# Kernel optimization log

Hardware: AMD Instinct MI355X
Metric: run time of the kernel (lower is better)

Reference implementation:

```python
"""One inference step of a hybrid diffusion / flow-matching backbone (4 interleaved layers).

Layer i uses token mixer (i mod 2): even layers = multi-head latent attention (low-rank
compressed KV, decoupled 2-D axial rotary key), odd layers = chunked gMLP spatial-gating
mixer. Each branch carries a Mamba-style SiLU gate path that multiplies the branch output
before its output projection. adaLN-style pre-RMSNorm modulation: shift/scale/gate from
SiLU(c) (latent) or SiLU(c_ctx) (context) through the per-layer linear map. Final RMSNorm.

Inputs:
  x_prompt  (BATCH, SEQ, D_MODEL)                         context tokens of new requests
  x_sample  (DEC_BATCH, DEC_SEQ, D_MODEL)                 noisy latent tokens (grid, GRID_W=64)
  cache_ckv (DEC_BATCH, N_ATTN_LAYERS, PAST_LEN, KV_RANK) cached normalised compressed KV of context
  cache_kpe (DEC_BATCH, N_ATTN_LAYERS, PAST_LEN, QK_ROPE) cached decoupled rotary key of context (no position)
  c         (DEC_BATCH, D_MODEL)                          conditioning vector of denoising requests
  c_ctx     (D_MODEL,)                                    learned context modulation vector
  + weights
Outputs (tuple):
  y_prompt  (BATCH, SEQ, D_MODEL)
  y_sample  (DEC_BATCH, DEC_SEQ, D_MODEL)
  new_ckv   (BATCH, N_ATTN_LAYERS, SEQ, KV_RANK)
  new_kpe   (BATCH, N_ATTN_LAYERS, SEQ, QK_ROPE)
"""
import jax, jax.numpy as jnp
from jax import lax

D_MODEL = 1024
BATCH = 32
SEQ = 256
DEPTH = 4
DEC_BATCH = 2
DEC_SEQ = 2048
PAST_LEN = 512

GRID_W = 64
N_MIXERS = 2
N_ATTN_LAYERS = (DEPTH + 1) // 2
N_CHUNK_LAYERS = DEPTH // 2
N_HEADS = 8
Q_RANK = 512
KV_RANK = 256
QK_NOPE = 128
QK_ROPE = 64
QK_DIM = QK_NOPE + QK_ROPE
V_DIM = 128
ATTN_WIDTH = N_HEADS * V_DIM
ATTN_IN = Q_RANK + KV_RANK + QK_ROPE + ATTN_WIDTH
AXIS_ROPE = QK_ROPE // 2
ROPE_THETA = 10000.0
Q_BLOCK = 128
CHUNK = 128
MLP_GROUPS = 8
MLP_WIDTH = 2 * D_MODEL
MLP_IN = 3 * MLP_WIDTH
EPS = 1e-6


def rmsnorm(x, g):
    xf = x.astype(jnp.float32)
    y = xf * lax.rsqrt(jnp.mean(xf * xf, axis=-1, keepdims=True) + EPS)
    return y.astype(x.dtype) * g


def layernorm(x, g, b):
    xf = x.astype(jnp.float32)
    mu = jnp.mean(xf, axis=-1, keepdims=True)
    var = jnp.mean(jnp.square(xf - mu), axis=-1, keepdims=True)
    y = (xf - mu) * lax.rsqrt(var + EPS)
    return y.astype(x.dtype) * g + b


def modulation(cond, w_mod, b_mod):
    m = (jax.nn.silu(cond) @ w_mod + b_mod).reshape(-1, 1, 3 * D_MODEL)
    return m[..., :D_MODEL], m[..., D_MODEL:2 * D_MODEL], m[..., 2 * D_MODEL:]


def axial_rope_tables(n_tokens, dtype):
    rows = n_tokens // GRID_W
    row = jnp.repeat(jnp.arange(rows, dtype=jnp.float32), GRID_W)
    col = jnp.tile(jnp.arange(GRID_W, dtype=jnp.float32), rows)
    inv = 1.0 / (ROPE_THETA ** (jnp.arange(0, AXIS_ROPE, 2, dtype=jnp.float32) / AXIS_ROPE))
    ang = jnp.concatenate([row[:, None] * inv, col[:, None] * inv], axis=-1)
    return jnp.cos(ang).astype(dtype), jnp.sin(ang).astype(dtype)


def _rotate(xa, ca, sa):
    half = xa.shape[-1] // 2
    x1, x2 = xa[..., :half], xa[..., half:]
    return jnp.concatenate([x1 * ca - x2 * sa, x1 * sa + x2 * ca], axis=-1)


def apply_axial_rope(x, cos, sin):
    h = AXIS_ROPE // 2
    xr, xc = x[..., :AXIS_ROPE], x[..., AXIS_ROPE:]
    return jnp.concatenate([_rotate(xr, cos[..., :h], sin[..., :h]),
                            _rotate(xc, cos[..., h:], sin[..., h:])], axis=-1)


def block_attention(q, k, v):
    b, tq, h, dqk = q.shape
    nb = tq // Q_BLOCK
    scale = dqk ** -0.5
    qb = q.reshape(b, nb, Q_BLOCK, h, dqk).swapaxes(0, 1)

    def one_block(qi):
        s = jnp.einsum('bqhd,bkhd->bhqk', qi, k).astype(jnp.float32) * scale
        p = jax.nn.softmax(s, axis=-1).astype(v.dtype)
        return jnp.einsum('bhqk,bkhd->bqhd', p, v)

    out = lax.map(one_block, qb)
    return out.swapaxes(0, 1).reshape(b, tq, h, v.shape[-1])


def mla_project(h, w_in, q_norm_g, kv_norm_g, w_uq):
    b, t, _ = h.shape
    proj = h @ w_in
    c_q = proj[..., :Q_RANK]
    c_kv = proj[..., Q_RANK:Q_RANK + KV_RANK]
    k_pe = proj[..., Q_RANK + KV_RANK:Q_RANK + KV_RANK + QK_ROPE]
    z = proj[..., Q_RANK + KV_RANK + QK_ROPE:]
    q = (rmsnorm(c_q, q_norm_g) @ w_uq).reshape(b, t, N_HEADS, QK_DIM)
    return q, rmsnorm(c_kv, kv_norm_g), k_pe, z


def mla_keys_values(ckv, k_pe, w_ukv):
    b, t, _ = ckv.shape
    kv = (ckv @ w_ukv).reshape(b, t, N_HEADS, QK_NOPE + V_DIM)
    k_nope, v = kv[..., :QK_NOPE], kv[..., QK_NOPE:]
    k_rope = jnp.broadcast_to(k_pe[:, :, None, :], (b, t, N_HEADS, QK_ROPE))
    return jnp.concatenate([k_nope, k_rope], axis=-1), v


def gated_out(o, z, w_o):
    return (o * jax.nn.silu(z)) @ w_o


def chunk_mlp(h, w_in, v_g, v_b, w_s, b_s, w_o):
    b, t, _ = h.shape
    proj = h @ w_in
    uv = jax.nn.gelu(proj[..., :2 * MLP_WIDTH])
    z = proj[..., 2 * MLP_WIDTH:]
    u, v = uv[..., :MLP_WIDTH], uv[..., MLP_WIDTH:]
    v = layernorm(v, v_g, v_b).reshape(b, t // CHUNK, CHUNK, MLP_GROUPS, MLP_WIDTH // MLP_GROUPS)
    s = jnp.einsum('gpq,bcqgd->bcpgd', w_s, v) + b_s.T[:, :, None]
    return gated_out(u * s.reshape(b, t, MLP_WIDTH), z, w_o)


def setup_inputs(seed: int = 0) -> dict:
    key = jax.random.key(seed)
    ks = jax.random.split(key, 24)
    f32 = jnp.float32
    nrm = lambda k, shape, s: jax.random.normal(k, shape, f32) * s
    gain = lambda k, shape: 1.0 + 0.02 * jax.random.normal(k, shape, f32)
    D = D_MODEL
    return {
        'x_prompt': nrm(ks[0], (BATCH, SEQ, D), 1.0),
        'x_sample': nrm(ks[1], (DEC_BATCH, DEC_SEQ, D), 1.0),
        'cache_ckv': nrm(ks[2], (DEC_BATCH, N_ATTN_LAYERS, PAST_LEN, KV_RANK), 1.0),
        'cache_kpe': nrm(ks[3], (DEC_BATCH, N_ATTN_LAYERS, PAST_LEN, QK_ROPE), 1.0),
        'c': nrm(ks[4], (DEC_BATCH, D), 1.0),
        'c_ctx': nrm(ks[5], (D,), 1.0),
        'norm_g': gain(ks[6], (DEPTH, D)),
        'w_mod': nrm(ks[7], (DEPTH, D, 3 * D), 0.5 * D ** -0.5),
        'b_mod': nrm(ks[8], (DEPTH, 3 * D), 0.02),
        'attn_w_in': nrm(ks[9], (N_ATTN_LAYERS, D, ATTN_IN), D ** -0.5),
        'attn_q_norm_g': gain(ks[10], (N_ATTN_LAYERS, Q_RANK)),
        'attn_kv_norm_g': gain(ks[11], (N_ATTN_LAYERS, KV_RANK)),
        'attn_w_uq': nrm(ks[12], (N_ATTN_LAYERS, Q_RANK, N_HEADS * QK_DIM), Q_RANK ** -0.5),
        'attn_w_ukv': nrm(ks[13], (N_ATTN_LAYERS, KV_RANK, N_HEADS * (QK_NOPE + V_DIM)), KV_RANK ** -0.5),
        'attn_w_o': nrm(ks[14], (N_ATTN_LAYERS, ATTN_WIDTH, D), ATTN_WIDTH ** -0.5),
        'mlp_w_in': nrm(ks[15], (N_CHUNK_LAYERS, D, MLP_IN), D ** -0.5),
        'mlp_v_norm_g': gain(ks[16], (N_CHUNK_LAYERS, MLP_WIDTH)),
        'mlp_v_norm_b': nrm(ks[17], (N_CHUNK_LAYERS, MLP_WIDTH), 0.02),
        'mlp_w_s': nrm(ks[18], (N_CHUNK_LAYERS, MLP_GROUPS, CHUNK, CHUNK), CHUNK ** -0.5),
        'mlp_b_s': 1.0 + nrm(ks[19], (N_CHUNK_LAYERS, MLP_GROUPS, CHUNK), 0.02),
        'mlp_w_o': nrm(ks[20], (N_CHUNK_LAYERS, MLP_WIDTH, D), MLP_WIDTH ** -0.5),
        'final_norm_g': gain(ks[21], (D,)),
    }


def reference(x_prompt, x_sample, cache_ckv, cache_kpe, c, c_ctx, norm_g, w_mod, b_mod,
              attn_w_in, attn_q_norm_g, attn_kv_norm_g, attn_w_uq, attn_w_ukv, attn_w_o,
              mlp_w_in, mlp_v_norm_g, mlp_v_norm_b, mlp_w_s, mlp_b_s, mlp_w_o, final_norm_g):
    t_lat = x_sample.shape[1]
    cos, sin = axial_rope_tables(t_lat, x_sample.dtype)
    xc, xl = x_prompt, x_sample
    ckv_out, kpe_out = [], []
    for layer in range(DEPTH):
        sh_c, sc_c, g_c = modulation(c_ctx, w_mod[layer], b_mod[layer])
        sh_l, sc_l, g_l = modulation(c, w_mod[layer], b_mod[layer])
        hc = rmsnorm(xc, norm_g[layer]) * (1.0 + sc_c) + sh_c
        hl = rmsnorm(xl, norm_g[layer]) * (1.0 + sc_l) + sh_l
        if layer % N_MIXERS == 0:
            a = layer // N_MIXERS
            q_c, ckv_c, kpe_c, z_c = mla_project(hc, attn_w_in[a], attn_q_norm_g[a], attn_kv_norm_g[a], attn_w_uq[a])
            k_c, v_c = mla_keys_values(ckv_c, kpe_c, attn_w_ukv[a])
            o_c = block_attention(q_c, k_c, v_c).reshape(hc.shape[0], hc.shape[1], ATTN_WIDTH)
            mix_c = gated_out(o_c, z_c, attn_w_o[a])
            ckv_out.append(ckv_c)
            kpe_out.append(kpe_c)
            q_l, ckv_l, kpe_l, z_l = mla_project(hl, attn_w_in[a], attn_q_norm_g[a], attn_kv_norm_g[a], attn_w_uq[a])
            q_l = jnp.concatenate([q_l[..., :QK_NOPE],
                                   apply_axial_rope(q_l[..., QK_NOPE:], cos[:, None, :], sin[:, None, :])], axis=-1)
            kpe_l = apply_axial_rope(kpe_l, cos, sin)
            k_l, v_l = mla_keys_values(ckv_l, kpe_l, attn_w_ukv[a])
            k_p, v_p = mla_keys_values(cache_ckv[:, a], cache_kpe[:, a], attn_w_ukv[a])
            o_l = block_attention(q_l, jnp.concatenate([k_p, k_l], axis=1),
                                  jnp.concatenate([v_p, v_l], axis=1)).reshape(hl.shape[0], t_lat, ATTN_WIDTH)
            mix_l = gated_out(o_l, z_l, attn_w_o[a])
        else:
            m = layer // N_MIXERS
            mix_c = chunk_mlp(hc, mlp_w_in[m], mlp_v_norm_g[m], mlp_v_norm_b[m], mlp_w_s[m], mlp_b_s[m], mlp_w_o[m])
            mix_l = chunk_mlp(hl, mlp_w_in[m], mlp_v_norm_g[m], mlp_v_norm_b[m], mlp_w_s[m], mlp_b_s[m], mlp_w_o[m])
        xc = xc + g_c * mix_c
        xl = xl + g_l * mix_l
    y_prompt = rmsnorm(xc, final_norm_g)
    y_sample = rmsnorm(xl, final_norm_g)
    new_ckv = jnp.stack(ckv_out, axis=1)
    new_kpe = jnp.stack(kpe_out, axis=1)
    return (y_prompt, y_sample, new_ckv, new_kpe)
```

## Files before the change

### kernel.hip

```cpp
#include <hip/hip_runtime.h>
#include <hip/hip_cooperative_groups.h>
#include <stdint.h>
#include <cstdio>
namespace cg = cooperative_groups;

typedef __attribute__((ext_vector_type(8))) short bf16x8;
typedef __attribute__((ext_vector_type(16))) float f32x16;
typedef unsigned short bf16_t;

#define DEV __device__ __forceinline__

constexpr int D = 1024;
constexpr int T = 12288;
constexpr int TC = 8192;
constexpr int KT = 13312;
constexpr float EPS = 1e-6f;

constexpr size_t SZ_WIN_A = (size_t)2 * 1920 * 1024 * 2;
constexpr size_t SZ_WUQ = (size_t)2 * 1536 * 512 * 2;
constexpr size_t SZ_WUKV = (size_t)2 * 2 * 2048 * 256 * 2;
constexpr size_t SZ_WO_A = (size_t)2 * 1024 * 1024 * 2;
constexpr size_t SZ_WIN_M = (size_t)2 * 6144 * 1024 * 2;
constexpr size_t SZ_WO_M = (size_t)2 * 1024 * 2048 * 2;
constexpr size_t SZ_WS = (size_t)2 * 8 * 128 * 128 * 2;
// ... 450 lines not shown
        }
      }
#pragma unroll
      for (int g = 0; g < 3; g++) {
        red[(w * 3 + g) * 128 + lane * 2] = a0[g];
        red[(w * 3 + g) * 128 + lane * 2 + 1] = a1[g];
      }
      __syncthreads();
      for (int i = tid; i < 384; i += 256) {
        int g = i >> 7, c = i & 127;
        float s = red[(0 * 3 + g) * 128 + c] + red[(1 * 3 + g) * 128 + c] + red[(2 * 3 + g) * 128 + c] +
                  red[(3 * 3 + g) * 128 + c];
        int n = ch * 128 + c;
        atomicAdd(&((float*)(p.ws + OFF_MODZ))[(l * 3 + g) * 3072 + n], s + (kq == 0 ? p.in[8][l * 3072 + n] : 0.f));
      }
      __syncthreads();
    } else if (it < N_MOD + N_TR) {
      const int i = it - N_MOD;
      const int t = i < 480 ? i : i < 672 ? 960 + (i - 480) : i < 928 ? 1344 + (i - 672) : 1856 + (i - 928);
      transpose_item(p, t, fl);
    } else {
      int t = it - N_MOD - N_TR;
      const float* src;
      bf16_t* dst;
      if (t < N_WS) {
        size_t e = (size_t)t * 2048 + tid * 8;
        src = p.in[18] + e;
        dst = (bf16_t*)(p.ws + OFF_WS) + e;
      } else if (t < N_WS + N_CKV) {
        t -= N_WS;
        size_t e = (size_t)t * 2048 + tid * 8;
        int col = e & 255;
        int rowi = (int)(e >> 8);
        int pp = rowi & 511, la = rowi >> 9, a = la & 1, lb = la >> 1;
        src = p.in[2] + e;
        dst = (bf16_t*)(p.ws + OFF_CKVK) + ((size_t)a * KT + TC + lb * 2560 + pp) * 256 + col;
      } else {
        t -= N_WS + N_CKV;
        size_t e = (size_t)t * 2048 + tid * 8;
        int col = e & 63;
        int rowi = (int)(e >> 6);
        int pp = rowi & 511, la = rowi >> 9, a = la & 1, lb = la >> 1;
        src = p.in[3] + e;
        dst = (bf16_t*)(p.ws + OFF_KPE) + ((size_t)a * KT + TC + lb * 2560 + pp) * 64 + col;
      }
      float4 v0 = *(const float4*)src, v1 = *(const float4*)(src + 4);
      *(uint4*)dst = make_uint4(pack2(v0.x, v0.y), pack2(v0.z, v0.w), pack2(v1.x, v1.y), pack2(v1.z, v1.w));
    }
  }
}

DEV void phase_prenorm(const Params& p, int layer) {
  const int tid_ = opaque_tid(); const int lane = tid_ & 63, w = tid_ >> 6;
  bf16_t* H = (bf16_t*)(p.ws + OFF_H);
  const float* mod = (const float*)(p.ws + OFF_MODZ);
  const float* ng = p.in[6] + layer * 1024;
  for (int row = blockIdx.x * 4 + w; row < T; row += gridDim.x * 4) {
    const float* xr = xrow_in(p, layer, row);
    float4 v[4];
    float ss = 0.f;
#pragma unroll
    for (int i = 0; i < 4; i++) {
      v[i] = *(const float4*)(xr + i * 256 + lane * 4);
      ss += v[i].x * v[i].x + v[i].y * v[i].y + v[i].z * v[i].z + v[i].w * v[i].w;
    }
    ss = wave_sum(ss);
    const float rstd = rsqrtf(ss * (1.f / 1024.f) + EPS);
    const float* sh = mod + (layer * 3 + tok_group(row)) * 3072;
    const float* sc = sh + 1024;
#pragma unroll
    for (int i = 0; i < 4; i++) {
      int c = i * 256 + lane * 4;
      float4 g = *(const float4*)(ng + c), s = *(const float4*)(sc + c), b = *(const float4*)(sh + c);
      float o0 = v[i].x * rstd * g.x * (1.f + s.x) + b.x;
      float o1 = v[i].y * rstd * g.y * (1.f + s.y) + b.y;
      float o2 = v[i].z * rstd * g.z * (1.f + s.z) + b.z;
      float o3 = v[i].w * rstd * g.w * (1.f + s.w) + b.w;
      *(uint2*)(H + ((size_t)(c >> 6) * T + row) * 64 + (c & 63)) = make_uint2(pack2(o0, o1), pack2(o2, o3));
    }
  }
}

DEV void phase_attn_inproj(const Params& p, int layer, int a, char* smem) {
  const bf16_t* H = (const bf16_t*)(p.ws + OFF_H);
  const bf16_t* W = (const bf16_t*)(p.ws + OFF_WIN_A) + (size_t)a * 1920 * 1024;
  bf16_t* CQ = (bf16_t*)(p.ws + OFF_CQ);
  bf16_t* ZS = (bf16_t*)(p.ws + OFF_ZS);
  bf16_t* CKVK = (bf16_t*)(p.ws + OFF_CKVK) + (size_t)a * KT * 256;
  bf16_t* KPE = (bf16_t*)(p.ws + OFF_KPE) + (size_t)a * KT * 64;
  float* statq = (float*)(p.ws + OFF_STATQ);
  float* statkv = (float*)(p.ws + OFF_STATKV);
  float* out_kpe = p.out + OUT_KPE;
  for (int j_ = blockIdx.x >> 3; j_ < 12 * 15; j_ += gridDim.x >> 3) {
    const int mt = (blockIdx.x & 7) * 12 + j_ % 12, nt = j_ / 12;
    const int m0 = mt * 128, n0 = nt * 128;
    auto epi = [=](f32x16(&acc)[2], int token, int wn, int lane) {
      const int r = lane & 31, h = lane >> 5;
      {
        if (nt < 6) {
          float ss = 0.f;
          bf16_t* dst = nt < 4 ? CQ + (size_t)token * 512 + n0 + wn * 64
                               : CKVK + (size_t)tok_keyrow(token) * 256 + (n0 - 512) + wn * 64;
#pragma unroll
          for (int fi = 0; fi < 2; fi++)
#pragma unroll
            for (int j = 0; j < 4; j++) {
              float v0 = acc[fi][4 * j], v1 = acc[fi][4 * j + 1], v2 = acc[fi][4 * j + 2],
                    v3 = acc[fi][4 * j + 3];
              ss += v0 * v0 + v1 * v1 + v2 * v2 + v3 * v3;
              *(uint2*)(dst + fi * 32 + h * 4 + 8 * j) = make_uint2(pack2(v0, v1), pack2(v2, v3));
            }
          ss += __shfl_xor(ss, 32);
          if (h == 0) {
            if (nt < 4) statq[token * 8 + nt * 2 + wn] = ss;
            else statkv[token * 4 + (nt - 4) * 2 + wn] = ss;
          }
        } else if (nt < 14) {
          bf16_t* dst = ZS + (size_t)token * 1024 + (n0 - 768) + wn * 64;
#pragma unroll
          for (int fi = 0; fi < 2; fi++)
#pragma unroll
            for (int j = 0; j < 4; j++) {
              float v0 = silu_f(acc[fi][4 * j]), v1 = silu_f(acc[fi][4 * j + 1]),
                    v2 = silu_f(acc[fi][4 * j + 2]), v3 = silu_f(acc[fi][4 * j + 3]);
              *(uint2*)(dst + fi * 32 + h * 4 + 8 * j) = make_uint2(pack2(v0, v1), pack2(v2, v3));
            }
        } else if (wn == 0) {
          if (token < TC) {
            float* od = out_kpe + ((size_t)((token >> 8) * 2 + a) * 256 + (token & 255)) * 64;
#pragma unroll
            for (int fi = 0; fi < 2; fi++)
#pragma unroll
              for (int j = 0; j < 4; j++)
                *(float4*)(od + fi * 32 + h * 4 + 8 * j) =
                    make_float4(acc[fi][4 * j], acc[fi][4 * j + 1], acc[fi][4 * j + 2], acc[fi][4 * j + 3]);
          } else {
            int s = (token - TC) & 2047;
            rope_pair(acc[0], s >> 6, h);
            rope_pair(acc[1], s & 63, h);
          }
          bf16_t* dst = KPE + (size_t)tok_keyrow(token) * 64;
#pragma unroll
          for (int fi = 0; fi < 2; fi++)
#pragma unroll
            for (int j = 0; j < 4; j++)
              *(uint2*)(dst + fi * 32 + h * 4 + 8 * j) =
                  make_uint2(pack2(acc[fi][4 * j], acc[fi][4 * j + 1]), pack2(acc[fi][4 * j + 2], acc[fi][4 * j + 3]));
        }
      }
    };
    gemm_tile_g<1024>(H + (size_t)m0 * 64, 64, W + (size_t)n0 * 64, 64, smem, m0, epi, (size_t)T * 64, (size_t)1920 * 64);
  }
}

DEV void phase_attn_up(const Params& p, int layer, int a, char* smem) {
  const bf16_t* CQ = (const bf16_t*)(p.ws + OFF_CQ);
  const bf16_t* WUQ = (const bf16_t*)(p.ws + OFF_WUQ) + (size_t)a * 1536 * 512;
  const bf16_t* CKVK = (const bf16_t*)(p.ws + OFF_CKVK) + (size_t)a * KT * 256;
  bf16_t* Q = (bf16_t*)(p.ws + OFF_Q);
  bf16_t* KN = (bf16_t*)(p.ws + OFF_KN);
  bf16_t* VT = (bf16_t*)(p.ws + OFF_VT);
  const float* statq = (const float*)(p.ws + OFF_STATQ);
  const float* statkv = (const float*)(p.ws + OFF_STATKV);
  constexpr int NQ = 96 * 12, NKV = 104 * 16, NCK = 128;
  const float qscale = 0.07216878364870322f * 1.4426950408889634f;
  const int xcd_ = blockIdx.x & 7;
  for (int t = blockIdx.x >> 3; t < (NQ + NKV + NCK) / 8; t += gridDim.x >> 3) {
    if (t < NQ / 8) {
      const int mt = xcd_ * 12 + t % 12, nt = t / 12;
      const int m0 = mt * 128, n0 = nt * 128;
      auto epi = [=](f32x16(&acc)[2], int token, int wn, int lane) {
        const int r = lane & 31, h = lane >> 5;
        const int b64 = (n0 + wn * 64) >> 6;
        const bool ropeblk = (b64 % 3) == 2;
        {
          const float4 s0 = *(const float4*)(statq + token * 8), s1 = *(const float4*)(statq + token * 8 + 4);
          const float ss = s0.x + s0.y + s0.z + s0.w + s1.x + s1.y + s1.z + s1.w;
          const float sc = rsqrtf(ss * (1.f / 512.f) + EPS) * qscale;
#pragma unroll
          for (int fi = 0; fi < 2; fi++)
#pragma unroll
            for (int e = 0; e < 16; e++) acc[fi][e] *= sc;
          if (ropeblk && token >= TC) {
            int s = (token - TC) & 2047;
            rope_pair(acc[0], s >> 6, h);
            rope_pair(acc[1], s & 63, h);
          }
          bf16_t* dst = Q + (size_t)token * 1536 + n0 + wn * 64;
#pragma unroll
          for (int fi = 0; fi < 2; fi++)
#pragma unroll
            for (int j = 0; j < 4; j++)
              *(uint2*)(dst + fi * 32 + h * 4 + 8 * j) =
                  make_uint2(pack2(acc[fi][4 * j], acc[fi][4 * j + 1]), pack2(acc[fi][4 * j + 2], acc[fi][4 * j + 3]));
        }
      };
      gemm_tile_g<512>(CQ + (size_t)m0 * 512, 512, WUQ + (size_t)n0 * 512, 512, smem, m0, epi);
    } else if (t < (NQ + NKV) / 8) {
      const int tt = t - NQ / 8;
      const int mt = xcd_ * 13 + tt % 13, nt = tt / 13;
      const int m0 = mt * 128, n0 = nt * 128;
      const bool isCache = (m0 >= TC) && (((m0 - TC) % 2560) < 512);
      const bf16_t* WUKV = (const bf16_t*)(p.ws + OFF_WUKV) + (size_t)(a * 2 + (isCache ? 1 : 0)) * 2048 * 256;
      const int head = nt >> 1;
      auto epi = [=](f32x16(&acc)[2], int token, int wn, int lane) {
        const int r = lane & 31, h = lane >> 5;
        {
          const int krow = token;
          float sc = 1.f;
          if (!isCache) {
            int token = krow;
            if (krow >= TC) {
              int u = krow - TC;
              int lb = u / 2560;
              token = TC + lb * 2048 + (u - lb * 2560 - 512);
            }
            const float4 s0 = *(const float4*)(statkv + token * 4);
            sc = rsqrtf((s0.x + s0.y + s0.z + s0.w) * (1.f / 256.f) + EPS);
          }
          if ((nt & 1) == 0) {
            bf16_t* dst = KN + (size_t)krow * 1024 + head * 128 + wn * 64;
#pragma unroll
            for (int fi = 0; fi < 2; fi++)
#pragma unroll
              for (int j = 0; j < 4; j++)
                *(uint2*)(dst + fi * 32 + h * 4 + 8 * j) =
                    make_uint2(pack2(acc[fi][4 * j] * sc, acc[fi][4 * j + 1] * sc),
                               pack2(acc[fi][4 * j + 2] * sc, acc[fi][4 * j + 3] * sc));
          } else {
            bf16_t* dst = VT + (size_t)(head * 128 + wn * 64) * KT + krow;
#pragma unroll
            for (int fi = 0; fi < 2; fi++)
#pragma unroll
              for (int e = 0; e < 16; e++) {
                int dv = fi * 32 + h * 4 + 8 * (e >> 2) + (e & 3);
                dst[(size_t)dv * KT] = f2bf(acc[fi][e] * sc);
              }
          }
        }
      };
      gemm_tile_g<256>(CKVK + (size_t)m0 * 256, 256, WUKV + (size_t)n0 * 256, 256, smem, m0, epi);
    } else {
      const int tt = xcd_ * 16 + (t - (NQ + NKV) / 8);
      const float* gk = p.in[11] + a * 256;
      float* oc = p.out + OUT_CKV;
      for (int i = threadIdx.x; i < 64 * 32; i += 256) {
        int token = tt * 64 + (i >> 5), c = (i & 31) * 8;
        const float4 s0 = *(const float4*)(statkv + token * 4);
        const float sc = rsqrtf((s0.x + s0.y + s0.z + s0.w) * (1.f / 256.f) + EPS);
        uint4 v = *(const uint4*)(CKVK + (size_t)token * 256 + c);
        float4 g0 = *(const float4*)(gk + c), g1 = *(const float4*)(gk + c + 4);
        float* od = oc + ((size_t)((token >> 8) * 2 + a) * 256 + (token & 255)) * 256 + c;
        *(float4*)od = make_float4(bflo(v.x) * sc * g0.x, bfhi(v.x) * sc * g0.y, bflo(v.y) * sc * g0.z, bfhi(v.y) * sc * g0.w);
        *(float4*)(od + 4) = make_float4(bflo(v.z) * sc * g1.x, bfhi(v.z) * sc * g1.y, bflo(v.w) * sc * g1.z, bfhi(v.w) * sc * g1.w);
      }
    }
  }
}

DEV void phase_attn_core(const Params& p, int a, char* smem) {
  const bf16_t* Q = (const bf16_t*)(p.ws + OFF_Q);
  const bf16_t* KN = (const bf16_t*)(p.ws + OFF_KN);
  const bf16_t* VT = (const bf16_t*)(p.ws + OFF_VT);
  const bf16_t* KPE = (const bf16_t*)(p.ws + OFF_KPE) + (size_t)a * KT * 64;
  bf16_t* ZS = (bf16_t*)(p.ws + OFF_ZS);
  bf16_t* sK = (bf16_t*)smem;
  bf16_t* sV = sK + 64 * 200;
  const int tid = opaque_tid(), lane = tid & 63, w = tid >> 6, r = lane & 31, h = lane >> 5;
  const int qh = w;
  const int xcd = blockIdx.x & 7, nloc = gridDim.x >> 3, local = blockIdx.x >> 3, nheavy = nloc >> 1;
  const bool heavyblk = local < nheavy;
  const int istart = heavyblk ? local : local - nheavy;
  const int istep = heavyblk ? nheavy : nloc - nheavy;
  const int iend = heavyblk ? 32 : 64;
  for (int item = istart; item < iend; item += istep) {
    int head, tq0, kr0, nkt;
    if (heavyblk) {
      int pair = xcd * 2 + (item >> 4);
      int lb = pair >> 3;
      head = pair & 7;
      tq0 = TC + lb * 2048 + (item & 15) * 128;
      kr0 = TC + lb * 2560;
      nkt = 40;
    } else {
      int pair = xcd * 32 + (item >> 1);
      int b = pair >> 3;
      head = pair & 7;
      tq0 = b * 256 + (item & 1) * 128;
      kr0 = b * 256;
      nkt = 4;
    }
    bf16x8 qf[12];
    {
      const bf16_t* qp = Q + (size_t)(tq0 + qh * 32 + r) * 1536 + head * 192 + h * 8;
#pragma unroll
      for (int kk = 0; kk < 12; kk++) qf[kk] = *(const bf16x8*)(qp + kk * 16);
    }
    f32x16 o[4];
#pragma unroll
    for (int d = 0; d < 4; d++)
#pragma unroll
      for (int e = 0; e < 16; e++) o[d][e] = 0.f;
    float m = -1e30f, l = 0.f;
    uint4 rk0, rk1, rk2, rk3, rk4, rk5, rv0, rv1, rv2, rv3;
    const int krow_ = tid >> 2, kpart = tid & 3, vrow = tid >> 1, vhalf = tid & 1;
    const bf16_t* kn_p = KN + (size_t)(kr0 + krow_) * 1024 + head * 128 + kpart * 32;
    const bf16_t* kpe_p = KPE + (size_t)(kr0 + krow_) * 64 + kpart * 16;
    const bf16_t* vt_p = VT + (size_t)(head * 128 + vrow) * KT + kr0 + vhalf * 32;
#define GLOADK(t_)                                                      \
  {                                                                     \
    const bf16_t* a_ = kn_p + (size_t)(t_) * 64 * 1024;                 \
    const bf16_t* b_ = kpe_p + (size_t)(t_) * 64 * 64;                  \
    rk0 = *(const uint4*)(a_);                                          \
    rk1 = *(const uint4*)(a_ + 8);                                      \
    rk2 = *(const uint4*)(a_ + 16);                                     \
    rk3 = *(const uint4*)(a_ + 24);                                     \
    rk4 = *(const uint4*)(b_);                                          \
    rk5 = *(const uint4*)(b_ + 8);                                      \
  }
#define GLOADV(t_)                                                      \
  {                                                                     \
    const bf16_t* a_ = vt_p + (t_) * 64;                                \
    rv0 = *(const uint4*)(a_);                                          \
    rv1 = *(const uint4*)(a_ + 8);                                      \
    rv2 = *(const uint4*)(a_ + 16);                                     \
    rv3 = *(const uint4*)(a_ + 24);                                     \
  }
    GLOADK(0);
    GLOADV(0);
    for (int t = 0; t < nkt; t++) {
      __syncthreads();
      {
        bf16_t* d_ = sK + krow_ * 200 + kpart * 32;
        *(uint4*)(d_) = rk0;
        *(uint4*)(d_ + 8) = rk1;
        *(uint4*)(d_ + 16) = rk2;
        *(uint4*)(d_ + 24) = rk3;
        bf16_t* e_ = sK + krow_ * 200 + 128 + kpart * 16;
        *(uint4*)(e_) = rk4;
        *(uint4*)(e_ + 8) = rk5;
        bf16_t* f_ = sV + vrow * 72 + vhalf * 32;
        *(uint4*)(f_) = rv0;
        *(uint4*)(f_ + 8) = rv1;
        *(uint4*)(f_ + 16) = rv2;
        *(uint4*)(f_ + 24) = rv3;
      }
      __syncthreads();
      if (t + 1 < nkt) GLOADK(t + 1);
      f32x16 sv[2];
#pragma unroll
      for (int ks = 0; ks < 2; ks++) {
#pragma unroll
        for (int e = 0; e < 16; e++) sv[ks][e] = 0.f;
        const bf16_t* kp = sK + (ks * 32 + r) * 200 + h * 8;
#pragma unroll
        for (int kk = 0; kk < 12; kk++) {
          bf16x8 kf = *(const bf16x8*)(kp + kk * 16);
          sv[ks] = __builtin_amdgcn_mfma_f32_32x32x16_bf16(kf, qf[kk], sv[ks], 0, 0, 0);
        }
      }
      float mx = sv[0][0];
#pragma unroll
      for (int e = 1; e < 16; e++) mx = fmaxf(mx, sv[0][e]);
#pragma unroll
      for (int e = 0; e < 16; e++) mx = fmaxf(mx, sv[1][e]);
      mx = fmaxf(mx, __shfl_xor(mx, 32));
      const float mnew = fmaxf(m, mx);
      const float alpha = __builtin_amdgcn_exp2f(m - mnew);
      m = mnew;
      float ps = 0.f;
#pragma unroll
      for (int ks = 0; ks < 2; ks++)
#pragma unroll
        for (int e = 0; e < 16; e++) {
          float pv = __builtin_amdgcn_exp2f(sv[ks][e] - mnew);
          sv[ks][e] = pv;
          ps += pv;
        }
      l = l * alpha + ps;
      if (t + 1 < nkt) GLOADV(t + 1);
      if (!__all(alpha == 1.f)) {
#pragma unroll
        for (int d = 0; d < 4; d++)
#pragma unroll
          for (int e = 0; e < 16; e++) o[d][e] *= alpha;
      }
#pragma unroll
      for (int ks = 0; ks < 2; ks++)
#pragma unroll
        for (int s2 = 0; s2 < 2; s2++) {
          union { bf16x8 v; unsigned u[4]; } pf;
#pragma unroll
          for (int e = 0; e < 4; e++) pf.u[e] = pack2(sv[ks][8 * s2 + 2 * e], sv[ks][8 * s2 + 2 * e + 1]);
#pragma unroll
          for (int d = 0; d < 4; d++) {
            const bf16_t* vp = sV + (d * 32 + r) * 72 + ks * 32 + 16 * s2 + 4 * h;
            union { bf16x8 v; uint2 u[2]; } vf;
            vf.u[0] = *(const uint2*)vp;
            vf.u[1] = *(const uint2*)(vp + 8);
            o[d] = __builtin_amdgcn_mfma_f32_32x32x16_bf16(vf.v, pf.v, o[d], 0, 0, 0);
          }
        }
    }
    {
    l += __shfl_xor(l, 32);
    const float inv = 1.f / l;
    bf16_t* zp = ZS + (size_t)(tq0 + qh * 32 + r) * 1024 + head * 128;
#pragma unroll
    for (int d = 0; d < 4; d++)
#pragma unroll
      for (int j = 0; j < 4; j++) {
        bf16_t* ap = zp + d * 32 + h * 4 + 8 * j;
        uint2 z = *(const uint2*)ap;
        float v0 = o[d][4 * j] * inv * bflo(z.x), v1 = o[d][4 * j + 1] * inv * bfhi(z.x);
        float v2 = o[d][4 * j + 2] * inv * bflo(z.y), v3 = o[d][4 * j + 3] * inv * bfhi(z.y);
        *(uint2*)ap = make_uint2(pack2(v0, v1), pack2(v2, v3));
      }
    }
  }
  if (a == 0 && !heavyblk) {
    __syncthreads();
    const int nlight = 8 * (nloc - nheavy), rank = xcd + 8 * (local - nheavy);
    for (int i = rank; i < 5280; i += nlight) {
      const int t = i < 480 ? 480 + i : i < 672 ? 1152 + (i - 480) : i < 928 ? 1600 + (i - 672)
                                    : i < 1184 ? 2112 + (i - 928) : 2368 + (i - 1184);
      transpose_item(p, t, (float*)smem);
    }
  }
}

template <int K>
DEV void phase_outproj(const Params& p, int layer, const bf16_t* A, const bf16_t* W, char* smem) {
  const float* mod = (const float*)(p.ws + OFF_MODZ);
  const float* x0 = layer == 0 ? p.in[0] : p.out;
  const float* x1 = layer == 0 ? p.in[1] : p.out + (size_t)TC * D;
  float* xout = p.out;
  for (int j_ = blockIdx.x >> 3; j_ < 8 * 8; j_ += gridDim.x >> 3) {
    const int mt = (blockIdx.x & 7) * 8 + (j_ & 7), nt = j_ >> 3;
    const int m0 = mt * 192, n0 = nt * 128;
    auto epi = [=](f32x16(&acc)[2], int token, int wn, int lane) {
      const int r = lane & 31, h = lane >> 5;
      {
        const float* gate = mod + (layer * 3 + tok_group(token)) * 3072 + 2048 + n0 + wn * 64;
        const float* xi = (token < TC ? x0 + (size_t)token * D : x1 + (size_t)(token - TC) * D) + n0 + wn * 64;
        float* xo = xout + (size_t)token * D + n0 + wn * 64;
#pragma unroll
        for (int fi = 0; fi < 2; fi++)
#pragma unroll
          for (int j = 0; j < 4; j++) {
            int c = fi * 32 + h * 4 + 8 * j;
            float4 g = *(const float4*)(gate + c), x = *(const float4*)(xi + c);
            *(float4*)(xo + c) = make_float4(x.x + g.x * acc[fi][4 * j], x.y + g.y * acc[fi][4 * j + 1],
                                             x.z + g.z * acc[fi][4 * j + 2], x.w + g.w * acc[fi][4 * j + 3]);
          }
      }
    };
    gemm_tile_g192<K>(A + (size_t)m0 * K, K, W + (size_t)n0 * K, K, smem, m0, epi);
  }
}

DEV void phase_mlp_inproj(const Params& p, int mi, char* smem) {
  const bf16_t* H = (const bf16_t*)(p.ws + OFF_H);
  const bf16_t* W = (const bf16_t*)(p.ws + OFF_WIN_M) + (size_t)mi * 6144 * 1024;
  bf16_t* UZ = (bf16_t*)(p.ws + OFF_UZ);
  bf16_t* GVT = (bf16_t*)(p.ws + OFF_GVT);
  float* statv = (float*)(p.ws + OFF_STATV);
  for (int j_ = blockIdx.x >> 3; j_ < 12 * 48; j_ += gridDim.x >> 3) {
    const int mt = (blockIdx.x & 7) * 12 + j_ % 12, nt = j_ / 12;
    const int m0 = mt * 128, n0 = nt * 128;
    auto epi = [=](f32x16(&acc)[2], int token, int wn, int lane) {
      const int r = lane & 31, h = lane >> 5;
      {
        if (nt < 32) {
          bf16_t* dst = UZ + (size_t)token * 2048 + nt * 64 + wn * 32;
#pragma unroll
          for (int j = 0; j < 4; j++) {
            float v0 = gelu_f(acc[0][4 * j]) * silu_f(acc[1][4 * j]);
            float v1 = gelu_f(acc[0][4 * j + 1]) * silu_f(acc[1][4 * j + 1]);
            float v2 = gelu_f(acc[0][4 * j + 2]) * silu_f(acc[1][4 * j + 2]);
            float v3 = gelu_f(acc[0][4 * j + 3]) * silu_f(acc[1][4 * j + 3]);
            *(uint2*)(dst + h * 4 + 8 * j) = make_uint2(pack2(v0, v1), pack2(v2, v3));
          }
        } else {
          const int ch0 = (nt - 32) * 128 + wn * 64;
          bf16_t* dst = GVT + ((size_t)(token >> 7) * 2048 + ch0) * 128 + (token & 127);
          float s1 = 0.f, s2 = 0.f;
#pragma unroll
          for (int fi = 0; fi < 2; fi++)
#pragma unroll
            for (int e = 0; e < 16; e++) {
              float g = gelu_f(acc[fi][e]);
              s1 += g;
              s2 += g * g;
              int ch = fi * 32 + h * 4 + 8 * (e >> 2) + (e & 3);
              dst[(size_t)ch * 128] = f2bf(g);
            }
          s1 += __shfl_xor(s1, 32);
          s2 += __shfl_xor(s2, 32);
          if (h == 0) *(float2*)(statv + ((size_t)token * 32 + (nt - 32) * 2 + wn) * 2) = make_float2(s1, s2);
        }
      }
    };
    gemm_tile_g<1024>(H + (size_t)m0 * 64, 64, W + (size_t)n0 * 64, 64, smem, m0, epi, (size_t)T * 64, (size_t)6144 * 64);
  }
}

struct LnXf {
  const float* smu;
  const float* vg;
  const float* vb;
  DEV uint4 operator()(uint4 v, int row, int kc) const {
    const float g = vg[row], b = vb[row];
    const float* mu = smu + kc;
    const float* rs = smu + 128 + kc;
    float f0 = (bflo(v.x) - mu[0]) * rs[0] * g + b, f1 = (bfhi(v.x) - mu[1]) * rs[1] * g + b;
    float f2 = (bflo(v.y) - mu[2]) * rs[2] * g + b, f3 = (bfhi(v.y) - mu[3]) * rs[3] * g + b;
    float f4 = (bflo(v.z) - mu[4]) * rs[4] * g + b, f5 = (bfhi(v.z) - mu[5]) * rs[5] * g + b;
    float f6 = (bflo(v.w) - mu[6]) * rs[6] * g + b, f7 = (bfhi(v.w) - mu[7]) * rs[7] * g + b;
    return make_uint4(pack2(f0, f1), pack2(f2, f3), pack2(f4, f5), pack2(f6, f7));
  }
};

DEV void phase_mlp_spatial(const Params& p, int mi, char* smem) {
  const bf16_t* WS = (const bf16_t*)(p.ws + OFF_WS) + (size_t)mi * 8 * 128 * 128;
  const bf16_t* GVT = (const bf16_t*)(p.ws + OFF_GVT);
  bf16_t* UZ = (bf16_t*)(p.ws + OFF_UZ);
  const float* statv = (const float*)(p.ws + OFF_STATV);
  float* smu = (float*)(smem + 2 * 2 * 128 * 72 * 2);
  for (int t = blockIdx.x; t < 96 * 16; t += gridDim.x) {
    const int c = t >> 4, g = (t >> 1) & 7, hf = t & 1;
    if (threadIdx.x < 128) {
      const float* sp = statv + (size_t)(c * 128 + threadIdx.x) * 64;
      float s1 = 0.f, s2 = 0.f;
#pragma unroll
      for (int i = 0; i < 16; i++) {
        float4 v = *(const float4*)(sp + 4 * i);
        s1 += v.x + v.z;
        s2 += v.y + v.w;
      }
      float mu = s1 * (1.f / 2048.f);
      float var = s2 * (1.f / 2048.f) - mu * mu;
      smu[threadIdx.x] = mu;
      smu[128 + threadIdx.x] = rsqrtf(fmaxf(var, 0.f) + EPS);
    }
    __syncthreads();
    const int ch0 = g * 256 + hf * 128;
    LnXf xf{smu, p.in[16] + mi * 2048 + ch0, p.in[17] + mi * 2048 + ch0};
    const float* bs = p.in[19] + (mi * 8 + g) * 128;
    auto epi = [=](f32x16(&acc)[2], int token, int wn, int lane) {
      const int r = lane & 31, h = lane >> 5;
      {
        const int pt = token;
        const float b = bs[pt];
        bf16_t* dst = UZ + (size_t)(c * 128 + pt) * 2048 + ch0 + wn * 64;
#pragma unroll
        for (int fi = 0; fi < 2; fi++)
#pragma unroll
          for (int j = 0; j < 4; j++) {
            bf16_t* ap = dst + fi * 32 + h * 4 + 8 * j;
            uint2 u = *(const uint2*)ap;
            float v0 = bflo(u.x) * (acc[fi][4 * j] + b), v1 = bfhi(u.x) * (acc[fi][4 * j + 1] + b);
            float v2 = bflo(u.y) * (acc[fi][4 * j + 2] + b), v3 = bfhi(u.y) * (acc[fi][4 * j + 3] + b);
            *(uint2*)ap = make_uint2(pack2(v0, v1), pack2(v2, v3));
          }
      }
    };
    gemm_tile<128>(WS + (size_t)g * 128 * 128, 128, GVT + ((size_t)c * 2048 + ch0) * 128, 128, smem, 0, epi, xf);
  }
}

DEV void phase_final(const Params& p) {
  const int tid_ = opaque_tid(); const int lane = tid_ & 63, w = tid_ >> 6;
  const float* fg = p.in[21];
  for (int row = blockIdx.x * 4 + w; row < T; row += gridDim.x * 4) {
    float* xr = p.out + (size_t)row * D;
    float4 v[4];
    float ss = 0.f;
#pragma unroll
    for (int i = 0; i < 4; i++) {
      v[i] = *(const float4*)(xr + i * 256 + lane * 4);
      ss += v[i].x * v[i].x + v[i].y * v[i].y + v[i].z * v[i].z + v[i].w * v[i].w;
    }
    ss = wave_sum(ss);
    const float rstd = rsqrtf(ss * (1.f / 1024.f) + EPS);
#pragma unroll
    for (int i = 0; i < 4; i++) {
      int c = i * 256 + lane * 4;
      float4 g = *(const float4*)(fg + c);
      *(float4*)(xr + c) = make_float4(v[i].x * rstd * g.x, v[i].y * rstd * g.y, v[i].z * rstd * g.z, v[i].w * rstd * g.w);
    }
  }
}

#define XB_TMO      128
#define XB_XCNT(j)  (256  + 64 * (j))
#define XB_XSUB(j)  (1280 + 64 * (j))
#define XB_XGEN(j)  (2304 + 64 * (j))
#define XB_TOP      3328
#define XB_TOPGEN   3392
#define XCD_BAR_WORDS 3456
#define XB_SPIN_CAP (1u << 18)
#define LAS __attribute__((address_space(3)))

__device__ __forceinline__ unsigned xb_ld(unsigned* p)              { return __hip_atomic_load(p, __ATOMIC_RELAXED, __HIP_MEMORY_SCOPE_AGENT); }
__device__ __forceinline__ unsigned xb_add(unsigned* p, unsigned v) { return __hip_atomic_fetch_add(p, v, __ATOMIC_RELAXED, __HIP_MEMORY_SCOPE_AGENT); }
__device__ __forceinline__ unsigned xb_xcc_id() { return (unsigned)__builtin_amdgcn_s_getreg((3 << 11) | 20) & 0xFu; }
#define XB_SPIN(cond, bar) do { unsigned _sp = 0; while (cond) { __builtin_amdgcn_s_sleep(1); \
    if ((++_sp & 255u) == 0u) { if (xb_ld(&(bar)[XB_TMO])) break; if (_sp > XB_SPIN_CAP) { atomicAdd(&(bar)[XB_TMO], 1u); break; } } } } while (0)

struct XcdBarrier {
    unsigned* bar; unsigned x;
    volatile LAS unsigned* st;
};

__device__ __forceinline__ XcdBarrier xcd_barrier_post(unsigned* bar, volatile LAS unsigned* st) {
    XcdBarrier b; b.bar = bar; b.x = xb_xcc_id(); b.st = st;
    if (threadIdx.x == 0) (void)xb_add(&bar[XB_XCNT(b.x)], 1u);
    return b;
}
__device__ __forceinline__ void xcd_barrier_complete(unsigned* bar, unsigned x, unsigned& nloc, unsigned& nx) {
    const unsigned G = gridDim.x * gridDim.y * gridDim.z;
    unsigned sum, cnt, mine, sp = 0u;
    for (;;) {
        sum = 0u; cnt = 0u; mine = 0u;
#pragma unroll
        for (unsigned j = 0; j < 16; ++j) { const unsigned c = xb_ld(&bar[XB_XCNT(j)]); sum += c; cnt += (c > 0u) ? 1u : 0u; mine = (j == x) ? c : mine; }
        if (sum == G) break;
        __builtin_amdgcn_s_sleep(1);
        if ((++sp & 255u) == 0u) { if (xb_ld(&bar[XB_TMO])) break; if (sp > XB_SPIN_CAP) { atomicAdd(&bar[XB_TMO], 1u); break; } }
    }
    nloc = mine > 0u ? mine : 1u; nx = cnt > 0u ? cnt : 1u;
}

__device__ __forceinline__ void xcd_barrier(const XcdBarrier& b) {
    asm volatile("s_waitcnt vmcnt(0)" ::: "memory");
    __syncthreads();
    if (threadIdx.x == 0) {
        unsigned* bar = b.bar;
        __builtin_amdgcn_s_waitcnt(0);
        unsigned nloc = b.st[0], nx = b.st[1];
        if (nloc == 0u) { xcd_barrier_complete(bar, b.x, nloc, nx); b.st[0] = nloc; b.st[1] = nx; }
        const unsigned old = xb_add(&bar[XB_XSUB(b.x)], 1u);
        const unsigned gen = old / nloc;
        if (old + 1u == (gen + 1u) * nloc) {
            __builtin_amdgcn_fence(__ATOMIC_RELEASE, "agent");
            asm volatile("s_waitcnt vmcnt(0)" ::: "memory");
            const unsigned og = xb_add(&bar[XB_TOP], 1u);
            const unsigned tg = og / nx;
            if (og + 1u == (tg + 1u) * nx) xb_add(&bar[XB_TOPGEN], 1u);
            else XB_SPIN(xb_ld(&bar[XB_TOPGEN]) == tg, bar);
            __builtin_amdgcn_fence(__ATOMIC_ACQUIRE, "agent");
            xb_add(&bar[XB_XGEN(b.x)], 1u);
            asm volatile("s_waitcnt vmcnt(0)" ::: "memory");
        } else {
            XB_SPIN(xb_ld(&bar[XB_XGEN(b.x)]) == gen, bar);
            __builtin_amdgcn_fence(__ATOMIC_ACQUIRE, "agent");
            asm volatile("s_waitcnt vmcnt(0)" ::: "memory");
        }
    }
    __syncthreads();
}


__global__ void __launch_bounds__(256, 2) fwd_megakernel(Params p) {
  extern __shared__ __attribute__((aligned(16))) char smem[];
  cg::grid_group grid = cg::this_grid();
  volatile LAS unsigned* xb_st = (volatile LAS unsigned*)(smem + LDS_MAIN);
  if (threadIdx.x == 0) { xb_st[0] = 0u; xb_st[1] = 0u; xb_st[2] = 0u; xb_st[3] = 0u; }
  __syncthreads();
  XcdBarrier xb = xcd_barrier_post((unsigned*)(p.ws + OFF_BAR), xb_st);
  if (p.lo < 0) grid.sync();
  int pc = 0;
#define PHASE(body)                         \
  {                                         \
    if (pc >= p.lo && pc < p.hi) {          \
      body;                                 \
      if (pc + 1 < p.hi) xcd_barrier(xb);   \
    }                                       \
    pc++;                                   \
  }
  PHASE(phase_prep(p, smem));
#pragma unroll 1
  for (int layer = 0; layer < 4; layer++) {
    const int a = layer >> 1;
    PHASE(phase_prenorm(p, layer));
    if ((layer & 1) == 0) {
      PHASE(phase_attn_inproj(p, layer, a, smem));
      PHASE(phase_attn_up(p, layer, a, smem));
      PHASE(phase_attn_core(p, a, smem));
      PHASE(phase_outproj<1024>(p, layer, (const bf16_t*)(p.ws + OFF_ZS),
                          (const bf16_t*)(p.ws + OFF_WO_A) + (size_t)a * 1024 * 1024, smem));
    } else {
      PHASE(phase_mlp_inproj(p, a, smem));
      PHASE(phase_mlp_spatial(p, a, smem));
      PHASE(phase_outproj<2048>(p, layer, (const bf16_t*)(p.ws + OFF_UZ),
                          (const bf16_t*)(p.ws + OFF_WO_M) + (size_t)a * 1024 * 2048, smem));
    }
  }
  PHASE(phase_final(p));
}

extern "C" void kernel_launch(void* const* d_in, const int* in_sizes, int n_in, void* d_out, int out_size, void* d_ws,
                              size_t ws_size, hipStream_t stream) {
  static int grid_blocks = 0;
  if (!grid_blocks) {
    hipFuncSetAttribute((const void*)fwd_megakernel, hipFuncAttributeMaxDynamicSharedMemorySize, LDS_BYTES);
// ... 20 lines not shown
```

Measured before the change: 1.505 ms.

## Double-buffer attention K/V tiles in LDS with 32-key steps and interleaved MFMA loads

The attention inner loop now works on 32-key sub-tiles instead of 64, with two LDS buffers, so the next tile is stored while the current one is computed. This removes one of the two __syncthreads per iteration. It also software-pipelines the LDS fragment loads against the MFMA chain using sched_barrier. Smaller tiles mean more iterations and more softmax rescale steps, and the new LDS layout (stride 40 for V) may change bank conflicts.

```diff
diff --git a/kernel.hip b/kernel.hip
--- a/kernel.hip
+++ b/kernel.hip
@@ -776,106 +776,118 @@
 #pragma unroll
       for (int e = 0; e < 16; e++) o[d][e] = 0.f;
     float m = -1e30f, l = 0.f;
-    uint4 rk0, rk1, rk2, rk3, rk4, rk5, rv0, rv1, rv2, rv3;
-    const int krow_ = tid >> 2, kpart = tid & 3, vrow = tid >> 1, vhalf = tid & 1;
-    const bf16_t* kn_p = KN + (size_t)(kr0 + krow_) * 1024 + head * 128 + kpart * 32;
-    const bf16_t* kpe_p = KPE + (size_t)(kr0 + krow_) * 64 + kpart * 16;
-    const bf16_t* vt_p = VT + (size_t)(head * 128 + vrow) * KT + kr0 + vhalf * 32;
-#define GLOADK(t_)                                                      \
+    uint4 rk0, rk1, rk2, rv0, rv1;
+    const int krow_ = tid >> 3, kpart = tid & 7, vrow = tid >> 1, vhalf = tid & 1;
+    const bf16_t* kn_p = KN + (size_t)(kr0 + krow_) * 1024 + head * 128 + kpart * 16;
+    const bf16_t* kpe_p = KPE + (size_t)(kr0 + krow_) * 64 + kpart * 8;
+    const bf16_t* vt_p = VT + (size_t)(head * 128 + vrow) * KT + kr0 + vhalf * 16;
+    bf16_t* sKb = (bf16_t*)smem;
+    bf16_t* sVb = sKb + 2 * 32 * 200;
+#define AGLOAD(t_)                                                      \
   {                                                                     \
-    const bf16_t* a_ = kn_p + (size_t)(t_) * 64 * 1024;                 \
-    const bf16_t* b_ = kpe_p + (size_t)(t_) * 64 * 64;                  \
+    const bf16_t* a_ = kn_p + (size_t)(t_) * 32 * 1024;                 \
     rk0 = *(const uint4*)(a_);                                          \
     rk1 = *(const uint4*)(a_ + 8);                                      \
-    rk2 = *(const uint4*)(a_ + 16);                                     \
-    rk3 = *(const uint4*)(a_ + 24);                                     \
-    rk4 = *(const uint4*)(b_);                                          \
-    rk5 = *(const uint4*)(b_ + 8);                                      \
-  }
-#define GLOADV(t_)                                                      \
+    rk2 = *(const uint4*)(kpe_p + (size_t)(t_) * 32 * 64);              \
+    const bf16_t* c_ = vt_p + (t_) * 32;                                \
+    rv0 = *(const uint4*)(c_);                                          \
+    rv1 = *(const uint4*)(c_ + 8);                                      \
+  }
+#define ASTORE(buf_)                                                    \
   {                                                                     \
-    const bf16_t* a_ = vt_p + (t_) * 64;                                \
-    rv0 = *(const uint4*)(a_);                                          \
-    rv1 = *(const uint4*)(a_ + 8);                                      \
-    rv2 = *(const uint4*)(a_ + 16);                                     \
-    rv3 = *(const uint4*)(a_ + 24);                                     \
-  }
-    GLOADK(0);
-    GLOADV(0);
-    for (int t = 0; t < nkt; t++) {
+    bf16_t* d_ = sKb + (buf_) * 32 * 200 + krow_ * 200;                 \
+    *(uint4*)(d_ + kpart * 16) = rk0;                                   \
+    *(uint4*)(d_ + kpart * 16 + 8) = rk1;                               \
+    *(uint4*)(d_ + 128 + kpart * 8) = rk2;                              \
+    bf16_t* f_ = sVb + (buf_) * 128 * 40 + vrow * 40 + vhalf * 16;      \
+    *(uint4*)(f_) = rv0;                                                \
+    *(uint4*)(f_ + 8) = rv1;                                            \
+  }
+    const int nt32 = nkt * 2;
+    AGLOAD(0);
+    ASTORE(0);
+    AGLOAD(1);
+    for (int t = 0; t < nt32; t++) {
       __syncthreads();
-      {
-        bf16_t* d_ = sK + krow_ * 200 + kpart * 32;
-        *(uint4*)(d_) = rk0;
-        *(uint4*)(d_ + 8) = rk1;
-        *(uint4*)(d_ + 16) = rk2;
-        *(uint4*)(d_ + 24) = rk3;
-        bf16_t* e_ = sK + krow_ * 200 + 128 + kpart * 16;
-        *(uint4*)(e_) = rk4;
-        *(uint4*)(e_ + 8) = rk5;
-        bf16_t* f_ = sV + vrow * 72 + vhalf * 32;
-        *(uint4*)(f_) = rv0;
-        *(uint4*)(f_ + 8) = rv1;
-        *(uint4*)(f_ + 16) = rv2;
-        *(uint4*)(f_ + 24) = rv3;
-      }
-      __syncthreads();
-      if (t + 1 < nkt) GLOADK(t + 1);
-      f32x16 sv[2];
-#pragma unroll
-      for (int ks = 0; ks < 2; ks++) {
-#pragma unroll
-        for (int e = 0; e < 16; e++) sv[ks][e] = 0.f;
-        const bf16_t* kp = sK + (ks * 32 + r) * 200 + h * 8;
-#pragma unroll
-        for (int kk = 0; kk < 12; kk++) {
-          bf16x8 kf = *(const bf16x8*)(kp + kk * 16);
-          sv[ks] = __builtin_amdgcn_mfma_f32_32x32x16_bf16(kf, qf[kk], sv[ks], 0, 0, 0);
-        }
-      }
-      float mx = sv[0][0];
-#pragma unroll
-      for (int e = 1; e < 16; e++) mx = fmaxf(mx, sv[0][e]);
-#pragma unroll
-      for (int e = 0; e < 16; e++) mx = fmaxf(mx, sv[1][e]);
+      if (t + 1 < nt32) {
+        ASTORE((t + 1) & 1);
+        if (t + 2 < nt32) AGLOAD(t + 2);
+      }
+      const bf16_t* sK = sKb + (t & 1) * 32 * 200;
+      const bf16_t* sV = sVb + (t & 1) * 128 * 40;
+      f32x16 sv;
+#pragma unroll
+      for (int e = 0; e < 16; e++) sv[e] = 0.f;
+#define ALDV(d_, s2_) ({ union { bf16x8 v; uint2 u[2]; } t_; const bf16_t* vp_ = vbase + (d_) * 1280 + 16 * (s2_); \
+                         t_.u[0] = *(const uint2*)vp_; t_.u[1] = *(const uint2*)(vp_ + 8); t_.v; })
+      const bf16_t* kp = sK + r * 200 + h * 8;
+      const bf16_t* vbase = sV + r * 40 + 4 * h;
+      bf16x8 kq0 = *(const bf16x8*)(kp), kq1 = *(const bf16x8*)(kp + 16), kq2 = *(const bf16x8*)(kp + 32),
+             kq3 = *(const bf16x8*)(kp + 48);
+#pragma unroll
+      for (int kk = 0; kk < 12; kk += 4) {
+        __builtin_amdgcn_sched_barrier(0);
+        sv = __builtin_amdgcn_mfma_f32_32x32x16_bf16(kq0, qf[kk], sv, 0, 0, 0);
+        if (kk + 4 < 12) kq0 = *(const bf16x8*)(kp + (kk + 4) * 16);
+        __builtin_amdgcn_sched_barrier(0);
+        sv = __builtin_amdgcn_mfma_f32_32x32x16_bf16(kq1, qf[kk + 1], sv, 0, 0, 0);
+        if (kk + 4 < 12) kq1 = *(const bf16x8*)(kp + (kk + 5) * 16);
+        __builtin_amdgcn_sched_barrier(0);
+        sv = __builtin_amdgcn_mfma_f32_32x32x16_bf16(kq2, qf[kk + 2], sv, 0, 0, 0);
+        if (kk + 4 < 12) kq2 = *(const bf16x8*)(kp + (kk + 6) * 16);
+        __builtin_amdgcn_sched_barrier(0);
+        sv = __builtin_amdgcn_mfma_f32_32x32x16_bf16(kq3, qf[kk + 3], sv, 0, 0, 0);
+        if (kk + 4 < 12) kq3 = *(const bf16x8*)(kp + (kk + 7) * 16);
+      }
+      __builtin_amdgcn_sched_barrier(0);
+      bf16x8 va = ALDV(0, 0), vb = ALDV(1, 0), vc = ALDV(2, 0), vd = ALDV(3, 0);
+      __builtin_amdgcn_sched_barrier(0);
+      float mx = sv[0];
+#pragma unroll
+      for (int e = 1; e < 16; e++) mx = fmaxf(mx, sv[e]);
       mx = fmaxf(mx, __shfl_xor(mx, 32));
       const float mnew = fmaxf(m, mx);
       const float alpha = __builtin_amdgcn_exp2f(m - mnew);
       m = mnew;
       float ps = 0.f;
 #pragma unroll
-      for (int ks = 0; ks < 2; ks++)
-#pragma unroll
-        for (int e = 0; e < 16; e++) {
-          float pv = __builtin_amdgcn_exp2f(sv[ks][e] - mnew);
-          sv[ks][e] = pv;
-          ps += pv;
-        }
+      for (int e = 0; e < 16; e++) {
+        float pv = __builtin_amdgcn_exp2f(sv[e] - mnew);
+        sv[e] = pv;
+        ps += pv;
+      }
       l = l * alpha + ps;
-      if (t + 1 < nkt) GLOADV(t + 1);
       if (!__all(alpha == 1.f)) {
 #pragma unroll
         for (int d = 0; d < 4; d++)
 #pragma unroll
           for (int e = 0; e < 16; e++) o[d][e] *= alpha;
       }
-#pragma unroll
-      for (int ks = 0; ks < 2; ks++)
-#pragma unroll
-        for (int s2 = 0; s2 < 2; s2++) {
-          union { bf16x8 v; unsigned u[4]; } pf;
-#pragma unroll
-          for (int e = 0; e < 4; e++) pf.u[e] = pack2(sv[ks][8 * s2 + 2 * e], sv[ks][8 * s2 + 2 * e + 1]);
-#pragma unroll
-          for (int d = 0; d < 4; d++) {
-            const bf16_t* vp = sV + (d * 32 + r) * 72 + ks * 32 + 16 * s2 + 4 * h;
-            union { bf16x8 v; uint2 u[2]; } vf;
-            vf.u[0] = *(const uint2*)vp;
-            vf.u[1] = *(const uint2*)(vp + 8);
-            o[d] = __builtin_amdgcn_mfma_f32_32x32x16_bf16(vf.v, pf.v, o[d], 0, 0, 0);
-          }
-        }
-    }
+      union { bf16x8 v; unsigned u[4]; } pf0, pf1;
+#pragma unroll
+      for (int e = 0; e < 4; e++) {
+        pf0.u[e] = pack2(sv[2 * e], sv[2 * e + 1]);
+        pf1.u[e] = pack2(sv[8 + 2 * e], sv[8 + 2 * e + 1]);
+      }
+      __builtin_amdgcn_sched_barrier(0);
+      o[0] = __builtin_amdgcn_mfma_f32_32x32x16_bf16(va, pf0.v, o[0], 0, 0, 0);
+      va = ALDV(0, 1);
+      __builtin_amdgcn_sched_barrier(0);
+      o[1] = __builtin_amdgcn_mfma_f32_32x32x16_bf16(vb, pf0.v, o[1], 0, 0, 0);
+      vb = ALDV(1, 1);
+      __builtin_amdgcn_sched_barrier(0);
+      o[2] = __builtin_amdgcn_mfma_f32_32x32x16_bf16(vc, pf0.v, o[2], 0, 0, 0);
+      vc = ALDV(2, 1);
+      __builtin_amdgcn_sched_barrier(0);
+      o[3] = __builtin_amdgcn_mfma_f32_32x32x16_bf16(vd, pf0.v, o[3], 0, 0, 0);
+      vd = ALDV(3, 1);
+      __builtin_amdgcn_sched_barrier(0);
+      o[0] = __builtin_amdgcn_mfma_f32_32x32x16_bf16(va, pf1.v, o[0], 0, 0, 0);
+      o[1] = __builtin_amdgcn_mfma_f32_32x32x16_bf16(vb, pf1.v, o[1], 0, 0, 0);
+      o[2] = __builtin_amdgcn_mfma_f32_32x32x16_bf16(vc, pf1.v, o[2], 0, 0, 0);
+      o[3] = __builtin_amdgcn_mfma_f32_32x32x16_bf16(vd, pf1.v, o[3], 0, 0, 0);
+    }
+    __syncthreads();
     {
     l += __shfl_xor(l, 32);
     const float inv = 1.f / l;
```

New measurement: 1.480 ms. Within noise of the previous version (-1.6%).
